# Kernel tuning notes

Hardware: AMD Instinct MI355X
Metric: run time of the kernel (lower is better)

The kernel has to match this reference:

```python
"""Hybrid diffusion / flow-matching backbone layer over latent tokens (parallel head groups).

Inputs:
  x      (BATCH, SEQ, D_MODEL)      noisy latent tokens on a GRID_W-wide latent grid
  c      (BATCH, D_MODEL)           conditioning vector (timestep + pooled condition)
  ctx    (BATCH, CTX_LEN, D_MODEL)  context tokens (un-noised prefix of the same trunk)
  c_ctx  (D_MODEL,)                 learned constant modulation vector for context tokens
  + per-layer weights (leading DEPTH axis) and a final RMSNorm gain.
Output:
  (BATCH, SEQ, D_MODEL) latent stream after DEPTH layers and the final RMSNorm.

Each layer: adaLN-modulated RMSNorm -> ONE combined input projection whose columns are
partitioned between two head groups (differential attention with 2-D axial rotary;
2-D neighbourhood attention with relative-position bias), each with its own SiLU gate path
-> concatenation over head groups -> ONE output projection -> adaLN-gated residual.
Latent queries attend (in one softmax) to their latent keys plus all context keys.
"""
import math
import jax, jax.numpy as jnp
from jax import lax
import numpy as np

D_MODEL = 2048
BATCH = 4
SEQ = 8192
DEPTH = 1

GRID_W = 64
CTX_LEN = 256
MIX_WIDTH = D_MODEL
DA_HEADS = 8
DA_QK_DIM = 64
DA_V_DIM = 2 * DA_QK_DIM
DA_WIDTH = DA_HEADS * DA_V_DIM
NA_HEADS = 8
NA_HEAD_DIM = 128
NA_WIDTH = NA_HEADS * NA_HEAD_DIM
NA_WIN_ROWS = 8
NA_WIN_COLS = 16
Q_BLOCK = 128
ROPE_BASE = 10000.0
NORM_EPS = 1e-6
SUBLN_EPS = 1e-5
IN_COLS = 4 * DA_WIDTH + 4 * NA_WIDTH
NA_OFF = 4 * DA_WIDTH


def rmsnorm(x, g, eps=NORM_EPS):
    xf = x.astype(jnp.float32)
    y = xf * lax.rsqrt(jnp.mean(xf * xf, axis=-1, keepdims=True) + eps)
    return (y * g.astype(jnp.float32)).astype(x.dtype)


def rope_1d(x, pos):
    half = x.shape[-1] // 2
    inv_freq = ROPE_BASE ** (-jnp.arange(half, dtype=jnp.float32) / half)
    ang = pos.astype(jnp.float32)[:, None] * inv_freq[None, :]
    cos = jnp.cos(ang).astype(x.dtype)
    sin = jnp.sin(ang).astype(x.dtype)
    x1, x2 = x[..., :half], x[..., half:]
    return jnp.concatenate([x1 * cos - x2 * sin, x2 * cos + x1 * sin], axis=-1)


def axial_rope(x, row_pos, col_pos):
    a = x.shape[-1] // 2
    return jnp.concatenate([rope_1d(x[..., :a], row_pos), rope_1d(x[..., a:], col_pos)], axis=-1)


def diff_attention(q, k, v, k_ctx, v_ctx, row_pos, col_pos, lam, subln_g, lambda_init):
    B, S, _ = q.shape
    n_ctx = k_ctx.shape[1]
    split_qk = lambda t, n: t.reshape(B, n, DA_HEADS, 2, DA_QK_DIM).transpose(0, 2, 3, 1, 4)
    split_v = lambda t, n: t.reshape(B, n, DA_HEADS, DA_V_DIM).transpose(0, 2, 1, 3)
    qh = axial_rope(split_qk(q, S), row_pos, col_pos) * (DA_QK_DIM ** -0.5)
    kh = axial_rope(split_qk(k, S), row_pos, col_pos)
    k_all = jnp.concatenate([kh, split_qk(k_ctx, n_ctx)], axis=3)
    v_all = jnp.concatenate([split_v(v, S), split_v(v_ctx, n_ctx)], axis=2)
    nb = S // Q_BLOCK
    q_blocks = jnp.moveaxis(qh.reshape(B, DA_HEADS, 2, nb, Q_BLOCK, DA_QK_DIM), 3, 0)

    def block(qb):
        s = jnp.einsum('bhiqd,bhikd->bhiqk', qb, k_all).astype(jnp.float32)
        p = jax.nn.softmax(s, axis=-1)
        attn = p[:, :, 0] - lam * p[:, :, 1]
        return jnp.einsum('bhqk,bhkd->bhqd', attn.astype(v_all.dtype), v_all)

    out = lax.map(block, q_blocks)
    out = out.transpose(1, 0, 3, 2, 4).reshape(B, S, DA_HEADS, DA_V_DIM)
    out = rmsnorm(out, subln_g, SUBLN_EPS) * (1.0 - lambda_init)
    return out.reshape(B, S, DA_WIDTH)


def neighbourhood_attention(q, k, v, k_ctx, v_ctx, rpb_l, rows):
    B, S, _ = q.shape
    n_ctx = k_ctx.shape[1]
    kr = min(NA_WIN_ROWS, rows)
    kc = min(NA_WIN_COLS, GRID_W)
    grid = lambda t: t.reshape(B, rows, GRID_W, NA_HEADS, NA_HEAD_DIM).transpose(0, 3, 1, 2, 4)
    qg = grid(q) * (NA_HEAD_DIM ** -0.5)
    kg = grid(k)
    vg = grid(v)
    kcx = k_ctx.reshape(B, n_ctx, NA_HEADS, NA_HEAD_DIM).transpose(0, 2, 1, 3)
    vcx = v_ctx.reshape(B, n_ctx, NA_HEADS, NA_HEAD_DIM).transpose(0, 2, 1, 3)
    j = np.arange(GRID_W)
    c0 = np.clip(j - kc // 2, 0, GRID_W - kc)
    col_idx_np = c0[:, None] + np.arange(kc)[None, :]
    col_off_np = col_idx_np - j[:, None] + (NA_WIN_COLS - 1)
    col_idx = jnp.asarray(col_idx_np, dtype=jnp.int32)
    bias_cols = rpb_l[:, :, jnp.asarray(col_off_np, dtype=jnp.int32)]
    n_win = kr * kc

    def row_block(args):
        r, q_row = args
        r0 = jnp.clip(r - kr // 2, 0, rows - kr)
        k_band = lax.dynamic_slice_in_dim(kg, r0, kr, axis=2)
        v_band = lax.dynamic_slice_in_dim(vg, r0, kr, axis=2)
        k_win = k_band[:, :, :, col_idx]
        v_win = v_band[:, :, :, col_idx]
        row_off = r0 + jnp.arange(kr, dtype=jnp.int32) - r + (NA_WIN_ROWS - 1)
        bias = jnp.transpose(bias_cols[:, row_off], (0, 2, 1, 3))
        s_win = jnp.einsum('bhqd,bhrqcd->bhqrc', q_row, k_win).astype(jnp.float32) + bias.astype(jnp.float32)
        s_ctx = jnp.einsum('bhqd,bhcd->bhqc', q_row, kcx).astype(jnp.float32)
        s = jnp.concatenate([s_win.reshape(B, NA_HEADS, GRID_W, n_win), s_ctx], axis=-1)
        p = jax.nn.softmax(s, axis=-1).astype(v.dtype)
        p_win = p[..., :n_win].reshape(B, NA_HEADS, GRID_W, kr, kc)
        return (jnp.einsum('bhqrc,bhrqcd->bhqd', p_win, v_win)
                + jnp.einsum('bhqc,bhcd->bhqd', p[..., n_win:], vcx))

    out = lax.map(row_block, (jnp.arange(rows, dtype=jnp.int32), jnp.moveaxis(qg, 2, 0)))
    return out.transpose(1, 0, 3, 2, 4).reshape(B, S, NA_WIDTH)


def setup_inputs(seed: int = 0) -> dict:
    key = jax.random.key(seed)
    ks = jax.random.split(key, 16)
    f32 = jnp.float32
    nrm = lambda k, shape, s: jax.random.normal(k, shape, f32) * s
    return {
        "x": nrm(ks[0], (BATCH, SEQ, D_MODEL), 1.0),
        "c": nrm(ks[1], (BATCH, D_MODEL), 1.0),
        "ctx": nrm(ks[2], (BATCH, CTX_LEN, D_MODEL), 1.0),
        "c_ctx": nrm(ks[3], (D_MODEL,), 1.0),
        "norm_g": 1.0 + nrm(ks[4], (DEPTH, D_MODEL), 0.02),
        "w_mod": nrm(ks[5], (DEPTH, D_MODEL, 3 * D_MODEL), 0.5 * D_MODEL ** -0.5),
        "b_mod": nrm(ks[6], (DEPTH, 3 * D_MODEL), 0.02),
        "w_in": nrm(ks[7], (DEPTH, D_MODEL, IN_COLS), D_MODEL ** -0.5),
        "w_out": nrm(ks[8], (DEPTH, MIX_WIDTH, D_MODEL), MIX_WIDTH ** -0.5),
        "lam_q1": nrm(ks[9], (DEPTH, DA_QK_DIM), 0.1),
        "lam_k1": nrm(ks[10], (DEPTH, DA_QK_DIM), 0.1),
        "lam_q2": nrm(ks[11], (DEPTH, DA_QK_DIM), 0.1),
        "lam_k2": nrm(ks[12], (DEPTH, DA_QK_DIM), 0.1),
        "subln_g": 1.0 + nrm(ks[13], (DEPTH, DA_V_DIM), 0.02),
        "rpb": nrm(ks[14], (DEPTH, NA_HEADS, 2 * NA_WIN_ROWS - 1, 2 * NA_WIN_COLS - 1), 0.1),
        "final_g": 1.0 + nrm(ks[15], (D_MODEL,), 0.02),
    }


def reference(x, c, ctx, c_ctx, norm_g, w_mod, b_mod, w_in, w_out, lam_q1, lam_k1, lam_q2, lam_k2, subln_g, rpb, final_g):
    B, S, _ = x.shape
    rows = S // GRID_W
    t = jnp.arange(S, dtype=jnp.int32)
    row_pos = t // GRID_W
    col_pos = t % GRID_W
    h = x
    for layer in range(DEPTH):
        lambda_init = 0.8 - 0.6 * math.exp(-0.3 * layer)
        wm, bm, wi = w_mod[layer], b_mod[layer], w_in[layer]
        shift, scale, gate = jnp.split(jax.nn.silu(c) @ wm + bm, 3, axis=-1)
        shift_c, scale_c = jnp.split(jax.nn.silu(c_ctx) @ wm[:, :2 * D_MODEL] + bm[:2 * D_MODEL], 2, axis=-1)
        hx = rmsnorm(h, norm_g[layer]) * (1.0 + scale[:, None]) + shift[:, None]
        hc = rmsnorm(ctx, norm_g[layer]) * (1.0 + scale_c) + shift_c
        proj = hx @ wi
        qa, ka, va, ga, qb, kb, vb, gb = jnp.split(proj, 8, axis=-1)
        ka_c, va_c = jnp.split(hc @ wi[:, DA_WIDTH:3 * DA_WIDTH], 2, axis=-1)
        kb_c, vb_c = jnp.split(hc @ wi[:, NA_OFF + NA_WIDTH:NA_OFF + 3 * NA_WIDTH], 2, axis=-1)
        lq1, lk1 = lam_q1[layer].astype(jnp.float32), lam_k1[layer].astype(jnp.float32)
        lq2, lk2 = lam_q2[layer].astype(jnp.float32), lam_k2[layer].astype(jnp.float32)
        lam = jnp.exp(jnp.sum(lq1 * lk1)) - jnp.exp(jnp.sum(lq2 * lk2)) + lambda_init
        oa = diff_attention(qa, ka, va, ka_c, va_c, row_pos, col_pos, lam, subln_g[layer], lambda_init)
        oa = oa * jax.nn.silu(ga)
        ob = neighbourhood_attention(qb, kb, vb, kb_c, vb_c, rpb[layer], rows) * jax.nn.silu(gb)
        mixed = jnp.concatenate([oa, ob], axis=-1) @ w_out[layer]
        h = h + gate[:, None] * mixed
    return rmsnorm(h, final_g)
```

## Files before the change

kernel.hip:

```cpp
#include <hip/hip_runtime.h>
#include <hip/hip_cooperative_groups.h>
#include <cstdio>
#include <cstdint>
namespace cg = cooperative_groups;

#define LAS __attribute__((address_space(3)))
typedef unsigned short bf16_t;
typedef short bf16x8 __attribute__((ext_vector_type(8)));
typedef short s16x4 __attribute__((ext_vector_type(4)));
typedef float f32x4 __attribute__((ext_vector_type(4)));
typedef float f32x16 __attribute__((ext_vector_type(16)));
typedef unsigned u32x4 __attribute__((ext_vector_type(4)));

constexpr int DM = 2048, NB = 4, SEQ = 8192, CTX = 256, NTOK = NB * SEQ, NCTX = NB * CTX, INC = 8192, SKV = SEQ + CTX;
constexpr float LOG2E = 1.4426950408889634f;
constexpr float C2A = 0.125f * LOG2E;
constexpr float C2B = 0.08838834764831845f * LOG2E;
constexpr size_t MiB = 1u << 20;
constexpr size_t WS_MOD = 0, WS_LAM = 128 * 1024, WS_ROPE = 192 * 1024, WS_WIN = 1 * MiB, WS_WOUT = 33 * MiB, WS_HX = 48 * MiB;
constexpr size_t WS_QA = 192 * MiB, WS_KA = 256 * MiB, WS_VA = 328 * MiB, WS_QB = 400 * MiB, WS_KB = 464 * MiB, WS_VB = 536 * MiB;
constexpr size_t WS_G = 608 * MiB, WS_MIX = 736 * MiB, WS_END = 864 * MiB;
constexpr int LDS_BYTES = 136192;

__device__ __forceinline__ unsigned cvtpk(float lo, float hi) { unsigned r; asm volatile("v_cvt_pk_bf16_f32 %0, %1, %2" : "=v"(r) : "v"(lo), "v"(hi)); return r; }
__device__ __forceinline__ float bf2f(bf16_t v) { return __uint_as_float((unsigned)v << 16); }
__device__ __forceinline__ float silu_f(float v) { return v * __builtin_amdgcn_rcpf(1.f + __builtin_amdgcn_exp2f(-v * LOG2E)); }
__device__ __forceinline__ float wave_sum(float v) {
#pragma unroll
    for (int o = 1; o < 64; o <<= 1) v += __shfl_xor(v, o);
    return v;
}

namespace pg8 {
constexpr int BM = 256, BK = 64, HALF = 128, HTB = HALF * BK * 2, NXCD = 8, WGM = 8;
__host__ __device__ __forceinline__ int lds_byte(int r, int c) { const int st = (r >> 4) * 2 + (c >> 5), rr = r & 15, cc = c & 31, ob = rr * 64 + cc * 2; return st * 1024 + (ob ^ (((ob >> 9) & 1) << 5)); }
__host__ __device__ __forceinline__ void stage_rc(int b, int& R, int& C) { const int st = b / 1024, sb = b % 1024, swz = sb ^ (((sb >> 9) & 1) << 5); R = (st >> 1) * 16 + swz / 64; C = (st & 1) * 32 + (swz % 64) / 2; }
__host__ __device__ __forceinline__ int perm32(int rho) { const int n = rho >> 4, i = rho & 15; return 8 * (i >> 2) + 4 * n + (i & 3); }
__host__ __device__ __forceinline__ int perm32inv(int q) { return 16 * ((q >> 2) & 1) + 4 * (q >> 3) + (q & 3); }
struct Unit { int pm, pn; };
struct Gemm { const bf16_t* A; const bf16_t* Bt; int K; };

struct Order {
    int nM, nN, nwg, G, c, nX;
    __device__ void init(int nM_, int nN_, int G_, int c_, int nX_) { nM = nM_; nN = nN_; nwg = nM * nN; G = G_; c = c_; nX = nX_; }
    __device__ bool next(int i, Unit& u) const {
        const int L = i * G + c; if (L >= nwg + nX) return false;
        if (L >= nwg) { const int e = L - nwg; u.pm = nM + (e >> 4); const int q = e & 15; u.pn = q < 8 ? 4 + q : 12 + q; return true; }
        int wgid = L; { const int q = nwg / NXCD, r = nwg % NXCD, xcd = wgid % NXCD, off = wgid / NXCD; wgid = (xcd < r ? xcd * (q + 1) : r * (q + 1) + (xcd - r) * q) + off; }
        const int nig = WGM * nN, gid = wgid / nig, fm = gid * WGM, gsz = (nM - fm) < WGM ? (nM - fm) : WGM;
        u.pm = fm + ((wgid % nig) % gsz); u.pn = (wgid % nig) / gsz; return true;
    }
};

template <class Epi>
__device__ __forceinline__ void gemm_phase(LAS unsigned char* lds, const Gemm g, const Order& S, const Epi& E) {
    int tid = threadIdx.x; asm volatile("" : "+v"(tid));
    const int wid = __builtin_amdgcn_readfirstlane(tid >> 6), lane = tid & 63, wr = wid >> 2, wc = wid & 3, fr = lane & 15, fq = lane >> 4;
    const int K = g.K, nt = K / BK;
    unsigned voffA[2], voffB[2];
#pragma unroll
    for (int i = 0; i < 2; ++i) { int R, C; stage_rc(tid * 16 + i * 8192, R, C); const int Rb = (R & ~31) + perm32(R & 31);
        voffA[i] = (unsigned)(R * K + C) * 2u; voffB[i] = (unsigned)(Rb * K + C) * 2u; }
    const size_t kstep = (size_t)(BK * 2);
    const size_t hstep = (size_t)HALF * K * 2;
    const size_t tstep = 2 * hstep;
    const unsigned ldsw = (unsigned)wid * 1024u;
    const int aoff = lds_byte(wr * 64 + fr, fq * 8), boff = lds_byte(wc * 32 + fr, fq * 8);
#define PG8_SA(b, h) (((b) * 2 + (h)) * HTB)
#define PG8_SB(b, h) ((4 + (b) * 2 + (h)) * HTB)
#define PG8_STAGE(bufoff, gbase, voff) do { _Pragma("unroll") for (int _i = 0; _i < 2; ++_i) \
        __builtin_amdgcn_global_load_lds((const unsigned*)((const char*)(gbase) + (voff)[_i]), (LAS unsigned*)(lds + (bufoff) + ldsw + _i * 8192), 16, 0, 0); } while (0)
#define PG8_LDA(dst, b, h) do { _Pragma("unroll") for (int m = 0; m < 4; ++m) _Pragma("unroll") for (int k = 0; k < 2; ++k) dst[m][k] = *(const LAS bf16x8*)(lds + PG8_SA(b, h) + aoff + m * 2048 + k * 1024); } while (0)
#define PG8_LDB(dst, b, h) do { _Pragma("unroll") for (int n = 0; n < 2; ++n) _Pragma("unroll") for (int k = 0; k < 2; ++k) dst[n][k] = *(const LAS bf16x8*)(lds + PG8_SB(b, h) + boff + n * 2048 + k * 1024); } while (0)
#define PG8_MMA(ai, bj, At, Bt) do { __builtin_amdgcn_s_setprio(1); _Pragma("unroll") for (int m = 0; m < 4; ++m) _Pragma("unroll") for (int n = 0; n < 2; ++n) _Pragma("unroll") for (int k = 0; k < 2; ++k) \
        acc[ai][bj][m][n] = __builtin_amdgcn_mfma_f32_16x16x32_bf16(Bt[n][k], At[m][k], acc[ai][bj][m][n], 0, 0, 0); __builtin_amdgcn_s_setprio(0); } while (0)
#define PG8_WAIT_V(n) asm volatile("s_waitcnt vmcnt(" #n ")" ::: "memory")
#define PG8_WAIT_L(n) asm volatile("s_waitcnt lgkmcnt(" #n ")" ::: "memory")
#define PG8_BAR __builtin_amdgcn_s_barrier()
#define PG8_SCHED __builtin_amdgcn_sched_barrier(0)
    Unit cur, nxt; int ui = 0;
    if (!S.next(0, cur)) return;
    f32x4 acc[2][2][4][2];
#pragma unroll
    for (int a = 0; a < 2; ++a)
#pragma unroll
        for (int b = 0; b < 2; ++b)
#pragma unroll
            for (int m = 0; m < 4; ++m)
#pragma unroll
                for (int n = 0; n < 2; ++n) acc[a][b][m][n] = (f32x4){0.f, 0.f, 0.f, 0.f};
    bf16x8 At[4][2], B0[2][2], B1[2][2];
    const char* cA = (const char*)g.A + (size_t)cur.pm * tstep; const char* cB = (const char*)g.Bt + (size_t)cur.pn * tstep;
    PG8_STAGE(PG8_SB(0, 0), cB, voffB); PG8_STAGE(PG8_SB(0, 1), cB + hstep, voffB); PG8_STAGE(PG8_SA(0, 0), cA, voffA); PG8_STAGE(PG8_SA(0, 1), cA + hstep, voffA);
    if (wr == 1) PG8_BAR;
    PG8_WAIT_V(2); PG8_BAR;
    PG8_STAGE(PG8_SB(1, 0), cB + kstep, voffB); PG8_STAGE(PG8_SA(1, 0), cA + kstep, voffA); PG8_STAGE(PG8_SB(1, 1), cB + hstep + kstep, voffB);
    PG8_WAIT_V(6); PG8_BAR;
    for (;;) {
        const bool has_next = S.next(ui + 1, nxt);
        const char* nA = has_next ? (const char*)g.A + (size_t)nxt.pm * tstep : cA; const char* nB = has_next ? (const char*)g.Bt + (size_t)nxt.pn * tstep : cB;
        for (int t = 0; t < nt; t += 2) {
            const bool last = (t == nt - 2);
            const char* a1 = cA + (size_t)(t + 1) * kstep;
            const char* a2 = last ? nA : cA + (size_t)(t + 2) * kstep; const char* b2 = last ? nB : cB + (size_t)(t + 2) * kstep;
            const char* a3 = a2 + kstep; const char* b3 = b2 + kstep;
            PG8_LDB(B0, 0, 0); PG8_LDB(B1, 0, 1); PG8_SCHED; PG8_LDA(At, 0, 0); PG8_STAGE(PG8_SA(1, 1), a1 + hstep, voffA);
            PG8_WAIT_V(8); PG8_WAIT_L(0); PG8_BAR; PG8_MMA(0, 0, At, B0); PG8_MMA(0, 1, At, B1); PG8_BAR; PG8_SCHED;
            PG8_LDA(At, 0, 1); PG8_STAGE(PG8_SB(0, 0), b2, voffB); PG8_STAGE(PG8_SB(0, 1), b2 + hstep, voffB); PG8_STAGE(PG8_SA(0, 0), a2, voffA);
            PG8_WAIT_V(8); PG8_WAIT_L(0); PG8_BAR; PG8_MMA(1, 0, At, B0); PG8_MMA(1, 1, At, B1); PG8_BAR; PG8_SCHED;
            PG8_LDB(B0, 1, 0); PG8_LDB(B1, 1, 1); PG8_SCHED; PG8_LDA(At, 1, 0); PG8_STAGE(PG8_SA(0, 1), a2 + hstep, voffA);
            PG8_WAIT_V(8); PG8_WAIT_L(0); PG8_BAR; PG8_MMA(0, 0, At, B0); PG8_MMA(0, 1, At, B1); PG8_BAR; PG8_SCHED;
            PG8_LDA(At, 1, 1); PG8_STAGE(PG8_SB(1, 0), b3, voffB); PG8_STAGE(PG8_SB(1, 1), b3 + hstep, voffB); PG8_STAGE(PG8_SA(1, 0), a3, voffA);
            PG8_WAIT_V(8); PG8_WAIT_L(0); PG8_BAR; PG8_MMA(1, 0, At, B0); PG8_MMA(1, 1, At, B1); PG8_BAR; PG8_SCHED;
        }
        if (wr == 0) PG8_BAR;
        E(acc, cur, wr, wc, fr, fq);
        if (!has_next) break;
#pragma unroll
        for (int a = 0; a < 2; ++a)
#pragma unroll
            for (int b = 0; b < 2; ++b)
#pragma unroll
                for (int m = 0; m < 4; ++m)
#pragma unroll
                    for (int n = 0; n < 2; ++n) acc[a][b][m][n] = (f32x4){0.f, 0.f, 0.f, 0.f};
        cur = nxt; cA = nA; cB = nB; ++ui;
        if (wr == 1) PG8_BAR;
    }
    PG8_WAIT_V(0);
    PG8_BAR;
#undef PG8_SA
#undef PG8_SB
#undef PG8_STAGE
#undef PG8_LDA
#undef PG8_LDB
#undef PG8_MMA
#undef PG8_WAIT_V
#undef PG8_WAIT_L
#undef PG8_BAR
#undef PG8_SCHED
}
}

struct EpiIn {
    static constexpr bool PERM = true;
    bf16_t *QA, *KA, *VA, *QB, *KB, *VB, *G; const float* rope;
    __device__ __forceinline__ void operator()(const f32x4 (&acc)[2][2][4][2], const pg8::Unit& u, int wr, int wc, int fr, int fq) const {
        const int type = u.pn >> 2, hb = (u.pn & 3) * 2;
        const bool isctx = u.pm >= 128;
        const int b = isctx ? u.pm - 128 : (u.pm >> 5);
        const int sbase = (isctx ? SEQ : (u.pm & 31) * 256) + wr * 64 + fr;
        const int dcol = wc * 32 + 8 * fq;
        if (type == 3 || type == 7) {
            bf16_t* gp = G + ((size_t)b * SEQ + sbase) * DM + (type == 7 ? 1024 : 0) + hb * 128 + dcol;
#pragma unroll
            for (int ai = 0; ai < 2; ++ai)
#pragma unroll
                for (int m = 0; m < 4; ++m)
#pragma unroll
                    for (int bj = 0; bj < 2; ++bj) {
                        const f32x4 v0 = acc[ai][bj][m][0], v1 = acc[ai][bj][m][1];
                        u32x4 w; w.x = cvtpk(silu_f(v0[0]), silu_f(v0[1])); w.y = cvtpk(silu_f(v0[2]), silu_f(v0[3]));
                        w.z = cvtpk(silu_f(v1[0]), silu_f(v1[1])); w.w = cvtpk(silu_f(v1[2]), silu_f(v1[3]));
                        *(u32x4*)(gp + (size_t)(ai * 128 + m * 16) * DM + bj * 128) = w;
                    }
            return;
        }
        bf16_t* base; int SK; float sc = 1.f;
        switch (type) {
            case 0: base = QA; SK = SEQ; sc = C2A; break;
            case 1: base = KA; SK = SKV; break;
            case 2: base = VA; SK = SKV; break;
            case 4: base = QB; SK = SEQ; sc = C2B; break;
            case 5: base = KB; SK = SKV; break;
            default: base = VB; SK = SKV; break;
        }
        const bool dorope = (type <= 1) && !isctx;
        bf16_t* op = base + ((size_t)(b * 8 + hb) * SK + sbase) * 128 + dcol;
        const size_t hstride = (size_t)SK * 128;
#pragma unroll
        for (int ai = 0; ai < 2; ++ai)
#pragma unroll
            for (int m = 0; m < 4; ++m) {
                f32x4 cs0 = {1.f, 0.f, 1.f, 0.f}, cs1 = {1.f, 0.f, 1.f, 0.f};
                if (dorope) { const int s = sbase + ai * 128 + m * 16; const int pos = (wc & 1) ? (s & 63) : (s >> 6);
                    const f32x4* rp = (const f32x4*)(rope + (size_t)(pos * 16 + 4 * fq) * 2); cs0 = rp[0]; cs1 = rp[1]; }
#pragma unroll
                for (int bj = 0; bj < 2; ++bj) {
                    const f32x4 x1 = acc[ai][bj][m][0], x2 = acc[ai][bj][m][1];
                    f32x4 y1, y2;
                    y1[0] = x1[0] * cs0[0] - x2[0] * cs0[1]; y2[0] = x2[0] * cs0[0] + x1[0] * cs0[1];
                    y1[1] = x1[1] * cs0[2] - x2[1] * cs0[3]; y2[1] = x2[1] * cs0[2] + x1[1] * cs0[3];
                    y1[2] = x1[2] * cs1[0] - x2[2] * cs1[1]; y2[2] = x2[2] * cs1[0] + x1[2] * cs1[1];
                    y1[3] = x1[3] * cs1[2] - x2[3] * cs1[3]; y2[3] = x2[3] * cs1[2] + x1[3] * cs1[3];
                    y1 = y1 * sc; y2 = y2 * sc;
                    u32x4 w; w.x = cvtpk(y1[0], y1[1]); w.y = cvtpk(y1[2], y1[3]); w.z = cvtpk(y2[0], y2[1]); w.w = cvtpk(y2[2], y2[3]);
                    *(u32x4*)(op + (size_t)(ai * 128 + m * 16) * 128 + bj * hstride) = w;
                }
            }
    }
};
struct EpiOut {
    static constexpr bool PERM = true;
    const float* x; const float* mod; float* out;
    __device__ __forceinline__ void operator()(const f32x4 (&acc)[2][2][4][2], const pg8::Unit& u, int wr, int wc, int fr, int fq) const {
        const int row0 = u.pm * 256 + wr * 64 + fr, b = u.pm >> 5, col0 = u.pn * 256 + wc * 32 + 8 * fq;
        f32x4 gv[2][2];
#pragma unroll
        for (int bj = 0; bj < 2; ++bj)
#pragma unroll
            for (int n = 0; n < 2; ++n) gv[bj][n] = *(const f32x4*)(mod + b * 6144 + 4096 + col0 + bj * 128 + 4 * n);
#pragma unroll
        for (int ai = 0; ai < 2; ++ai)
#pragma unroll
            for (int m = 0; m < 4; ++m) {
                const size_t ro = (size_t)(row0 + ai * 128 + m * 16) * DM + col0;
#pragma unroll
                for (int bj = 0; bj < 2; ++bj) {
                    const f32x4 x0 = *(const f32x4*)(x + ro + bj * 128), x1 = *(const f32x4*)(x + ro + bj * 128 + 4);
                    *(f32x4*)(out + ro + bj * 128) = x0 + gv[bj][0] * acc[ai][bj][m][0];
                    *(f32x4*)(out + ro + bj * 128 + 4) = x1 + gv[bj][1] * acc[ai][bj][m][1];
                }
            }
    }
};

#define KSWZ(row, colB) ((row) * 256 + ((colB) ^ (((row) & 7) << 4)))
#define SBAR() __builtin_amdgcn_sched_barrier(0)
__device__ __forceinline__ int crow(int r, int hi) { return (r & 3) + 8 * (r >> 2) + 4 * hi; }
__device__ __forceinline__ int v_st(int k, int c) { const int kk = (k & ~0xC) | ((k & 4) << 1) | ((k & 8) >> 1); return ((kk >> 3) * 4 + (c >> 5)) * 512 + ((kk & 7) * 32 + (c & 31)) * 2; }
__device__ __forceinline__ int v_rd_base(int lane) { return ((lane & 3) << 3) | (((lane >> 2) & 3) << 6) | (((lane >> 4) & 1) << 5) | (((lane >> 5) & 1) << 8); }
constexpr int v_rd_off(int d0, int ks, int half) { return d0 * 512 + ks * 4096 + half * 2048; }
template <int OFF> __device__ __forceinline__ s16x4 tr_read(int vb) {
    s16x4 r; asm volatile("ds_read_b64_tr_b16 %0, %1 offset:%2" : "=&v"(r) : "v"(vb), "i"(OFF) : "memory"); return r;
}
template <int D0> __device__ __forceinline__ void pv_one(f32x16& od, int vb, bf16x8 pa0, bf16x8 pa1, bf16x8 pa2, bf16x8 pa3) {
    const s16x4 l0 = tr_read<v_rd_off(D0, 0, 0)>(vb), h0 = tr_read<v_rd_off(D0, 0, 1)>(vb), l1 = tr_read<v_rd_off(D0, 1, 0)>(vb), h1 = tr_read<v_rd_off(D0, 1, 1)>(vb);
    const s16x4 l2 = tr_read<v_rd_off(D0, 2, 0)>(vb), h2 = tr_read<v_rd_off(D0, 2, 1)>(vb), l3 = tr_read<v_rd_off(D0, 3, 0)>(vb), h3 = tr_read<v_rd_off(D0, 3, 1)>(vb);
    asm volatile("s_waitcnt lgkmcnt(0)" ::: "memory"); SBAR();
#define PK(L, H) (bf16x8){L[0], L[1], L[2], L[3], H[0], H[1], H[2], H[3]}
    od = __builtin_amdgcn_mfma_f32_32x32x16_bf16(pa0, PK(l0, h0), od, 0, 0, 0);
    od = __builtin_amdgcn_mfma_f32_32x32x16_bf16(pa1, PK(l1, h1), od, 0, 0, 0);
    od = __builtin_amdgcn_mfma_f32_32x32x16_bf16(pa2, PK(l2, h2), od, 0, 0, 0);
    od = __builtin_amdgcn_mfma_f32_32x32x16_bf16(pa3, PK(l3, h3), od, 0, 0, 0);
#undef PK
}

template <int NMAP, int D0> __device__ __forceinline__ void pv_all(f32x16 (&o)[NMAP][4], int vb, const bf16x8 (&pa)[NMAP][4]) {
    const s16x4 l0 = tr_read<v_rd_off(D0, 0, 0)>(vb), h0 = tr_read<v_rd_off(D0, 0, 1)>(vb), l1 = tr_read<v_rd_off(D0, 1, 0)>(vb), h1 = tr_read<v_rd_off(D0, 1, 1)>(vb);
    const s16x4 l2 = tr_read<v_rd_off(D0, 2, 0)>(vb), h2 = tr_read<v_rd_off(D0, 2, 1)>(vb), l3 = tr_read<v_rd_off(D0, 3, 0)>(vb), h3 = tr_read<v_rd_off(D0, 3, 1)>(vb);
    asm volatile("s_waitcnt lgkmcnt(0)" ::: "memory"); SBAR();
#define PK(L, H) (bf16x8){L[0], L[1], L[2], L[3], H[0], H[1], H[2], H[3]}
    const bf16x8 v0 = PK(l0, h0), v1 = PK(l1, h1), v2 = PK(l2, h2), v3 = PK(l3, h3);
#undef PK
#pragma unroll
    for (int mp = 0; mp < NMAP; ++mp) o[mp][D0] = __builtin_amdgcn_mfma_f32_32x32x16_bf16(pa[mp][0], v0, o[mp][D0], 0, 0, 0);
#pragma unroll
    for (int mp = 0; mp < NMAP; ++mp) o[mp][D0] = __builtin_amdgcn_mfma_f32_32x32x16_bf16(pa[mp][1], v1, o[mp][D0], 0, 0, 0);
#pragma unroll
    for (int mp = 0; mp < NMAP; ++mp) o[mp][D0] = __builtin_amdgcn_mfma_f32_32x32x16_bf16(pa[mp][2], v2, o[mp][D0], 0, 0, 0);
#pragma unroll
    for (int mp = 0; mp < NMAP; ++mp) o[mp][D0] = __builtin_amdgcn_mfma_f32_32x32x16_bf16(pa[mp][3], v3, o[mp][D0], 0, 0, 0);
}

struct AttnP { const bf16_t *QA, *KA, *VA, *QB, *KB, *VB, *G; bf16_t* MIX; const float *subln_g, *rpb, *lam; };

template <int MODE, bool FAST>
__device__ __forceinline__ int attn_item(const AttnP& a, int b, int h, int blk, char* lds) {
    constexpr int NMAP = MODE == 0 ? 2 : 1, KD0 = MODE == 0 ? 4 : 8, NT = MODE == 0 ? SKV / 64 : 16;
    constexpr float THR = 8.f;
    int tid = threadIdx.x; asm volatile("" : "+v"(tid));
    const int wid = __builtin_amdgcn_readfirstlane(tid >> 6), lane = tid & 63, r32 = lane & 31, hi = lane >> 5;
    char* V_lds = lds; char* K_lds = lds + 32768;
    float* wsf = (float*)(lds + 65536) + wid * 64;
    float* rpbz = (float*)(lds + 65536 + 2048);
    float* rpbs = rpbz + 128;
    char* Qw = lds + 70656 + wid * 8192;
    const size_t bh = (size_t)(b * 8 + h);
    const int qrow = 4 * blk + (wid >> 1), half = wid & 1;
    const int qtok = MODE == 0 ? blk * 256 + wid * 32 : qrow * 64 + half * 32;
    const int ulo = min(max(4 * blk - 4, 0), 116), r0w = min(max(qrow - 4, 0), 120);
    {
        const bf16_t* Qg = (MODE == 0 ? a.QA : a.QB) + (bh * SEQ + qtok) * 128;
#pragma unroll
        for (int i = 0; i < 8; ++i) { const int row = i * 4 + (lane >> 4), c16 = lane & 15;
            const bf16x8 qv = *(const bf16x8*)(Qg + (size_t)row * 128 + c16 * 8);
            *(bf16x8*)(Qw + KSWZ(row, c16 * 16)) = qv; }
    }
    const char* Kh = (const char*)((MODE == 0 ? a.KA : a.KB) + bh * SKV * 128);
    const char* Vh = (const char*)((MODE == 0 ? a.VA : a.VB) + bh * SKV * 128);
    unsigned voffK, voffV;
    {
        const int krow = 4 * wid + (lane >> 4), kch = (lane & 15) ^ (krow & 7);
        voffK = (unsigned)(krow * 256 + kch * 16);
        const int sub = 2 * wid + (lane >> 5), kk = (sub >> 2) * 8 + ((lane & 31) >> 2), cblk = sub & 3;
        const int kreal = kk;
        voffV = (unsigned)(kreal * 256 + (cblk * 32 + (lane & 3) * 8) * 2);
    }
    const int vb0 = (int)(uintptr_t)V_lds + v_rd_base(lane);
    int koff[4];
#pragma unroll
    for (int i = 0; i < 4; ++i) koff[i] = r32 * 256 + (((2 * i + hi) ^ (r32 & 7)) << 4);
    if (MODE == 1) { for (int i = tid; i < 768; i += 512) { const int k = i - 128; rpbz[i] = (k >= 0 && k < 465) ? a.rpb[h * 465 + k] * LOG2E : 0.f; } }
    f32x16 negm0 = f32x16{}, negm1 = f32x16{};
    if (MODE == 1 && FAST) { const int j = half * 32 + r32, c0 = min(max(j - 8, 0), 48);
#pragma unroll
        for (int r = 0; r < 16; ++r) { const int kc = crow(r, hi); negm0[r] = ((unsigned)(kc - c0) < 16u) ? 0.f : -1e30f; negm1[r] = ((unsigned)(kc + 32 - c0) < 16u) ? 0.f : -1e30f; } }
    f32x16 o[NMAP][4]; float m_reg[NMAP], l_reg[NMAP];
#pragma unroll
    for (int mp = 0; mp < NMAP; ++mp) { m_reg[mp] = -1e30f; l_reg[mp] = 0.f;
#pragma unroll
        for (int d = 0; d < 4; ++d) o[mp][d] = f32x16{}; }
#define TROW(t) (MODE == 0 ? (t) * 64 : ((t) < 4 ? SEQ + (t) * 64 : (ulo + (t) - 4) * 64))
#define STAGE(t, bi) do { const size_t g0_ = (size_t)TROW(t) * 256; _Pragma("unroll") for (int ii_ = 0; ii_ < 2; ++ii_) { \
        __builtin_amdgcn_global_load_lds((const unsigned*)(Kh + g0_ + ii_ * 8192 + voffK), (LAS unsigned*)((LAS unsigned char*)K_lds + (bi) * 16384 + wid * 1024 + ii_ * 8192), 16, 0, 0); \
        __builtin_amdgcn_global_load_lds((const unsigned*)(Vh + g0_ + ii_ * 8192 + voffV), (LAS unsigned*)((LAS unsigned char*)V_lds + (bi) * 16384 + wid * 1024 + ii_ * 8192), 16, 0, 0); } } while (0)
    STAGE(0, 0);
    asm volatile("s_waitcnt vmcnt(0) lgkmcnt(0)" ::: "memory");
    __syncthreads();
#pragma nounroll
    for (int t = 0; t < NT; ++t) {
        const int cur = t & 1;
        if (t + 1 < NT) STAGE(t + 1, cur ^ 1);
        bool active = true; int br = 0;
        if (MODE == 1 && t >= 4) { br = ulo + t - 4; active = (br >= r0w) && (br <= r0w + 7); }
        if (active) {
            const char* Kc = K_lds + cur * 16384; const int vb = vb0 + cur * 16384;
            bf16x8 pa[NMAP][4];
#pragma unroll
            for (int mp = 0; mp < NMAP; ++mp) {
                SBAR();
                f32x16 p0 = f32x16{}, p1 = f32x16{};
                if (MODE == 1 && FAST && t >= 4) { p0 = negm0; p1 = negm1; }
#pragma unroll
                for (int d0 = 0; d0 < KD0; ++d0) { const int dd = (MODE == 0 ? mp * 4 : 0) + d0; const int off = koff[dd & 3] + (dd >> 2) * 128;
                    const bf16x8 k0 = *(const bf16x8*)(Kc + off); const bf16x8 k1 = *(const bf16x8*)(Kc + off + 8192);
                    const bf16x8 qf = *(const bf16x8*)(Qw + off);
                    p0 = __builtin_amdgcn_mfma_f32_32x32x16_bf16(k0, qf, p0, 0, 0, 0);
                    p1 = __builtin_amdgcn_mfma_f32_32x32x16_bf16(k1, qf, p1, 0, 0, 0);
                    if ((d0 & 1) == 1) SBAR(); }
                if (MODE == 1 && FAST && t >= 4) {
                    const float* bp = rpbs + (br - qrow + 7) * 31 + 15 - (half * 32 + r32) + 4 * hi;
#pragma unroll
                    for (int r = 0; r < 16; ++r) { p0[r] += bp[(r & 3) + 8 * (r >> 2)]; p1[r] += bp[32 + (r & 3) + 8 * (r >> 2)]; }
                }
                if (MODE == 1 && !FAST && t >= 4) {
                    const int j = half * 32 + r32, c0 = min(max(j - 8, 0), 48);
                    const float* bp = rpbs + (br - qrow + 7) * 31 + 15 - j;
#pragma unroll
                    for (int r = 0; r < 16; ++r) { const int kc = crow(r, hi); const bool ok = (unsigned)(kc - c0) < 16u; const float bv = bp[ok ? kc : j];
                        p0[r] = ok ? p0[r] + bv : -1e30f; }
#pragma unroll
                    for (int r = 0; r < 16; ++r) { const int kc = 32 + crow(r, hi); const bool ok = (unsigned)(kc - c0) < 16u; const float bv = bp[ok ? kc : j];
                        p1[r] = ok ? p1[r] + bv : -1e30f; }
                }
                float alpha = 1.f;
                if (FAST) {
                    float psa = 0.f, psb = 0.f;
#pragma unroll
                    for (int r = 0; r < 16; ++r) { p0[r] = __builtin_amdgcn_exp2f(p0[r]); psa += p0[r]; }
#pragma unroll
                    for (int r = 0; r < 16; ++r) { p1[r] = __builtin_amdgcn_exp2f(p1[r]); psb += p1[r]; }
                    l_reg[mp] += psa + psb;
                } else {
                float pmax = p0[0];
#pragma unroll
                for (int r = 1; r < 16; ++r) pmax = fmaxf(pmax, p0[r]);
#pragma unroll
                for (int r = 0; r < 16; ++r) pmax = fmaxf(pmax, p1[r]);
                { auto rr = __builtin_amdgcn_permlane32_swap(__float_as_uint(pmax), __float_as_uint(pmax), false, false);
                  pmax = fmaxf(__uint_as_float(rr[0]), __uint_as_float(rr[1])); }
                float mn = m_reg[mp];
                if (!__all(pmax - m_reg[mp] <= THR)) { mn = fmaxf(m_reg[mp], pmax); alpha = __builtin_amdgcn_exp2f(m_reg[mp] - mn); m_reg[mp] = mn; }
                float ps = 0.f;
#pragma unroll
                for (int r = 0; r < 16; ++r) { p0[r] = __builtin_amdgcn_exp2f(p0[r] - mn); ps += p0[r]; }
#pragma unroll
                for (int r = 0; r < 16; ++r) { p1[r] = __builtin_amdgcn_exp2f(p1[r] - mn); ps += p1[r]; }
                { auto rr = __builtin_amdgcn_permlane32_swap(__float_as_uint(ps), __float_as_uint(ps), false, false);
                  ps = __uint_as_float(rr[0]) + __uint_as_float(rr[1]); }
                l_reg[mp] = l_reg[mp] * alpha + ps;
                }
#define PK4(P, BASE, OUT) do { u32x4 w = {cvtpk(P[BASE + 0], P[BASE + 1]), cvtpk(P[BASE + 2], P[BASE + 3]), cvtpk(P[BASE + 4], P[BASE + 5]), cvtpk(P[BASE + 6], P[BASE + 7])}; \
    OUT = *reinterpret_cast<bf16x8*>(&w); } while (0)
                PK4(p0, 0, pa[mp][0]); PK4(p0, 8, pa[mp][1]); PK4(p1, 0, pa[mp][2]); PK4(p1, 8, pa[mp][3]);
#undef PK4
                if (!FAST && __any(alpha < 1.f)) {
                    if (hi == 0) wsf[r32] = alpha;
                    asm volatile("s_waitcnt lgkmcnt(0)" ::: "memory");
#pragma unroll
                    for (int r = 0; r < 16; ++r) { const float al = wsf[crow(r, hi)];
#pragma unroll
                        for (int d = 0; d < 4; ++d) o[mp][d][r] *= al; }
                }
            }
            SBAR();
            pv_all<NMAP, 0>(o, vb, pa); pv_all<NMAP, 1>(o, vb, pa); pv_all<NMAP, 2>(o, vb, pa); pv_all<NMAP, 3>(o, vb, pa);
        }
        asm volatile("s_waitcnt vmcnt(0)" ::: "memory");
        __syncthreads();
    }
#undef TROW
#undef STAGE
    if (FAST) {
        bool bad = false;
#pragma unroll
        for (int mp = 0; mp < NMAP; ++mp) { auto rr = __builtin_amdgcn_permlane32_swap(__float_as_uint(l_reg[mp]), __float_as_uint(l_reg[mp]), false, false);
            l_reg[mp] = __uint_as_float(rr[0]) + __uint_as_float(rr[1]); bad = bad || !(l_reg[mp] <= 1.0e30f); }
        if (lane == 0) rpbz[wid] = __any(bad) ? 1.f : 0.f;
        __syncthreads();
        float anyb = 0.f;
#pragma unroll
        for (int w = 0; w < 8; ++w) anyb += rpbz[w];
        __syncthreads();
        if (anyb != 0.f) return 1;
    }
    const float lam = MODE == 0 ? a.lam[0] : 0.f;
    if (hi == 0) { wsf[r32] = 1.f / l_reg[0]; if (MODE == 0) wsf[32 + r32] = lam / l_reg[NMAP - 1]; }
    asm volatile("s_waitcnt lgkmcnt(0)" ::: "memory");
    const size_t obase = ((size_t)b * SEQ + qtok) * DM + (MODE == 0 ? 0 : 1024) + h * 128 + r32;
    float sg[4];
#pragma unroll
    for (int d = 0; d < 4; ++d) sg[d] = MODE == 0 ? a.subln_g[d * 32 + r32] * 0.8f : 1.f;
#pragma unroll
    for (int r = 0; r < 16; ++r) {
        const int cr = crow(r, hi);
        const float ra = wsf[cr];
        float v[4];
        if (MODE == 0) {
            const float rb = wsf[32 + cr];
            float ss = 0.f;
#pragma unroll
            for (int d = 0; d < 4; ++d) { v[d] = o[0][d][r] * ra - o[NMAP - 1][d][r] * rb; ss += v[d] * v[d]; }
            ss += __shfl_xor(ss, 1); ss += __shfl_xor(ss, 2); ss += __shfl_xor(ss, 4); ss += __shfl_xor(ss, 8); ss += __shfl_xor(ss, 16);
            const float rstd = rsqrtf(ss * (1.f / 128.f) + 1e-5f);
#pragma unroll
            for (int d = 0; d < 4; ++d) v[d] *= rstd * sg[d];
        } else {
#pragma unroll
            for (int d = 0; d < 4; ++d) v[d] = o[0][d][r] * ra;
        }
        const size_t ro = obase + (size_t)cr * DM;
#pragma unroll
        for (int d = 0; d < 4; ++d) { const float gg = bf2f(a.G[ro + d * 32]); a.MIX[ro + d * 32] = (bf16_t)(cvtpk(v[d] * gg, 0.f) & 0xffffu); }
    }
    return 0;
}

struct Params {
    const float *x, *c, *ctx, *c_ctx, *norm_g, *w_mod, *b_mod, *w_in, *w_out, *lq1, *lk1, *lq2, *lk2, *subln_g, *rpb, *final_g;
    float* out; unsigned char* ws;
};

__device__ __forceinline__ void transpose_item(const float* W, int K, int N, bf16_t* WT, LAS float* scr, int item, int lane, int perm_below) {
    const int nblk = N / 32, kb = item / nblk, nb = item % nblk, k0 = 64 * kb, n0 = 32 * nb;
#pragma unroll 8
    for (int i = 0; i < 32; ++i) { const int kk = 2 * i + (lane >> 5); scr[kk * 33 + (lane & 31)] = W[(size_t)(k0 + kk) * N + n0 + (lane & 31)]; }
    asm volatile("s_waitcnt lgkmcnt(0)" ::: "memory");
    const int c = lane & 7; const bool pr = n0 < perm_below;
#pragma unroll
    for (int j = 0; j < 4; ++j) { const int n = (lane >> 3) + 8 * j; const int ns = pr ? pg8::perm32inv(n) : n; const LAS float* s = scr + (8 * c) * 33 + ns;
        u32x4 o; o.x = cvtpk(s[0 * 33], s[1 * 33]); o.y = cvtpk(s[2 * 33], s[3 * 33]); o.z = cvtpk(s[4 * 33], s[5 * 33]); o.w = cvtpk(s[6 * 33], s[7 * 33]);
        *(u32x4*)(WT + (size_t)(n0 + n) * K + k0 + 8 * c) = o; }
    asm volatile("s_waitcnt lgkmcnt(0)" ::: "memory");
}

__global__ void __launch_bounds__(512, 2) fwd_megakernel(Params p) {
    extern __shared__ __attribute__((aligned(16))) unsigned char lds[];
    cg::grid_group grid = cg::this_grid();
    const int bid = blockIdx.x, G = gridDim.x;
#define TIDS() int tid = threadIdx.x; asm volatile("" : "+v"(tid)); const int lane = tid & 63, wid = __builtin_amdgcn_readfirstlane(tid >> 6); (void)lane; (void)wid;
#define WSPTRS() unsigned char* ws = p.ws; asm volatile("" : "+s"(ws)); \
    float* mod = (float*)(ws + WS_MOD); float* lamp = (float*)(ws + WS_LAM); float* rope = (float*)(ws + WS_ROPE); \
    bf16_t* WinT = (bf16_t*)(ws + WS_WIN); bf16_t* WoutT = (bf16_t*)(ws + WS_WOUT); bf16_t* HX = (bf16_t*)(ws + WS_HX); \
    bf16_t* QA = (bf16_t*)(ws + WS_QA); bf16_t* KA = (bf16_t*)(ws + WS_KA); bf16_t* VA = (bf16_t*)(ws + WS_VA); \
    bf16_t* QB = (bf16_t*)(ws + WS_QB); bf16_t* KB = (bf16_t*)(ws + WS_KB); bf16_t* VB = (bf16_t*)(ws + WS_VB); \
    bf16_t* GB = (bf16_t*)(ws + WS_G); bf16_t* MIX = (bf16_t*)(ws + WS_MIX); \
    (void)mod; (void)lamp; (void)rope; (void)WinT; (void)WoutT; (void)HX; (void)QA; (void)KA; (void)VA; (void)QB; (void)KB; (void)VB; (void)GB; (void)MIX;
    { WSPTRS(); TIDS();
    if (bid < 192) {
        const int cgp = bid % 12, kc = bid / 12;
        float* sl = (float*)lds;
        for (int i = tid; i < 640; i += 512) { const int bb = i >> 7, k = kc * 128 + (i & 127); const float v = bb < 4 ? p.c[bb * DM + k] : p.c_ctx[k]; sl[i] = v / (1.f + expf(-v)); }
        __syncthreads();
        const int col = cgp * 512 + tid;
        float a0 = 0.f, a1 = 0.f, a2 = 0.f, a3 = 0.f, a4 = 0.f;
        const float* wp = p.w_mod + (size_t)(kc * 128) * 6144 + col;
#pragma unroll 8
        for (int k = 0; k < 128; ++k) { const float w = wp[(size_t)k * 6144]; a0 += sl[k] * w; a1 += sl[128 + k] * w; a2 += sl[256 + k] * w; a3 += sl[384 + k] * w; a4 += sl[512 + k] * w; }
        if (kc == 0) { const float bm = p.b_mod[col]; a0 += bm; a1 += bm; a2 += bm; a3 += bm; a4 += bm; }
        atomicAdd(mod + col, a0); atomicAdd(mod + 6144 + col, a1); atomicAdd(mod + 2 * 6144 + col, a2); atomicAdd(mod + 3 * 6144 + col, a3); atomicAdd(mod + 4 * 6144 + col, a4);
        __syncthreads();
    } else if (bid < 196) {
        const int idx = (bid - 192) * 512 + tid, pos = idx >> 4, i = idx & 15;
        const float inv = powf(10000.f, -(float)i / 16.f), ang = (float)pos * inv;
        rope[2 * idx] = cosf(ang); rope[2 * idx + 1] = sinf(ang);
    } else if (bid == 196 && wid == 0) {
        const float d1 = wave_sum(p.lq1[lane] * p.lk1[lane]), d2 = wave_sum(p.lq2[lane] * p.lk2[lane]);
        if (lane == 0) lamp[0] = expf(d1) - expf(d2) + 0.2f;
    }
    {
        LAS float* scr = (LAS float*)((LAS unsigned char*)lds + wid * 16384);
        const int gw = bid * 8 + wid, NGW = G * 8;
        constexpr int I_IN = (DM / 64) * (INC / 32), I_OUT = (DM / 64) * (DM / 32);
        for (int it = gw; it < I_IN + I_OUT; it += NGW) {
            if (it < I_IN) transpose_item(p.w_in, DM, INC, WinT, scr, it, lane, 2048);
            else transpose_item(p.w_out, DM, DM, WoutT, scr, it - I_IN, lane, 0);
        }
    }
    }
    grid.sync();

    { WSPTRS(); TIDS();
        const int gw = bid * 8 + wid, NGW = G * 8;
        for (int R = gw; R < NTOK + NCTX; R += NGW) {
            const float* src = R < NTOK ? p.x + (size_t)R * DM : p.ctx + (size_t)(R - NTOK) * DM;
            const float* mr = mod + (R < NTOK ? (R >> 13) : 4) * 6144;
            f32x4 v[8]; float ss = 0.f;
#pragma unroll
            for (int j = 0; j < 8; ++j) { v[j] = *(const f32x4*)(src + j * 256 + lane * 4); ss += (v[j].x * v[j].x + v[j].y * v[j].y) + (v[j].z * v[j].z + v[j].w * v[j].w); }
            const float rstd = rsqrtf(wave_sum(ss) * (1.f / DM) + 1e-6f);
            bf16_t* orow = HX + (size_t)R * DM;
#pragma unroll
            for (int j = 0; j < 8; ++j) { const int k = j * 256 + lane * 4;
                const f32x4 g4 = *(const f32x4*)(p.norm_g + k), sh = *(const f32x4*)(mr + k), sc4 = *(const f32x4*)(mr + 2048 + k);
                const f32x4 y = v[j] * rstd * g4 * (sc4 + 1.f) + sh;
                uint2 w; w.x = cvtpk(y.x, y.y); w.y = cvtpk(y.z, y.w); *(uint2*)(orow + k) = w; }
        }
    }
    grid.sync();

    { WSPTRS();
        pg8::Gemm g{HX, WinT, DM}; pg8::Order S; S.init(NTOK / 256, INC / 256, G, bid, 64);
        EpiIn E{QA, KA, VA, QB, KB, VB, GB, rope};
        pg8::gemm_phase<EpiIn>((LAS unsigned char*)lds, g, S, E);
    }
    grid.sync();

    { WSPTRS();
        AttnP ap{QA, KA, VA, QB, KB, VB, GB, MIX, p.subln_g, p.rpb, lamp};
        unsigned badmask = 0u; int it = 0;
        for (int L = bid; L < 1024; L += G, ++it) { const int xcd = L & 7, rest = L >> 3, blk = rest & 31, bh = xcd + 8 * (rest >> 5);
            if (attn_item<0, true>(ap, bh >> 3, bh & 7, blk, (char*)lds)) badmask |= 1u << (it & 31); }
        badmask = __builtin_amdgcn_readfirstlane(badmask);
        if (badmask) { it = 0;
            for (int L = bid; L < 1024; L += G, ++it) { const int xcd = L & 7, rest = L >> 3, blk = rest & 31, bh = xcd + 8 * (rest >> 5);
                if ((badmask >> (it & 31)) & 1u) attn_item<0, false>(ap, bh >> 3, bh & 7, blk, (char*)lds); } }
    }
    { WSPTRS();
        AttnP ap{QA, KA, VA, QB, KB, VB, GB, MIX, p.subln_g, p.rpb, lamp};
        unsigned badmask = 0u; int it = 0;
        for (int L = bid; L < 1024; L += G, ++it) { const int xcd = L & 7, rest = L >> 3, blk = rest & 31, bh = xcd + 8 * (rest >> 5);
            if (attn_item<1, true>(ap, bh >> 3, bh & 7, blk, (char*)lds)) badmask |= 1u << (it & 31); }
        badmask = __builtin_amdgcn_readfirstlane(badmask);
        if (badmask) { it = 0;
            for (int L = bid; L < 1024; L += G, ++it) { const int xcd = L & 7, rest = L >> 3, blk = rest & 31, bh = xcd + 8 * (rest >> 5);
                if ((badmask >> (it & 31)) & 1u) attn_item<1, false>(ap, bh >> 3, bh & 7, blk, (char*)lds); } }
    }
    grid.sync();

    { WSPTRS();
        pg8::Gemm g{MIX, WoutT, DM}; pg8::Order S; S.init(NTOK / 256, DM / 256, G, bid, 0);
        EpiOut E{p.x, mod, p.out};
        pg8::gemm_phase<EpiOut>((LAS unsigned char*)lds, g, S, E);
    }
    grid.sync();

    { TIDS();
        const int gw = bid * 8 + wid, NGW = G * 8;
        for (int R = gw; R < NTOK; R += NGW) {
            float* row = p.out + (size_t)R * DM;
            f32x4 v[8]; float ss = 0.f;
#pragma unroll
            for (int j = 0; j < 8; ++j) { v[j] = *(const f32x4*)(row + j * 256 + lane * 4); ss += (v[j].x * v[j].x + v[j].y * v[j].y) + (v[j].z * v[j].z + v[j].w * v[j].w); }
            const float rstd = rsqrtf(wave_sum(ss) * (1.f / DM) + 1e-6f);
#pragma unroll
            for (int j = 0; j < 8; ++j) { const int k = j * 256 + lane * 4; const f32x4 g4 = *(const f32x4*)(p.final_g + k); *(f32x4*)(row + k) = v[j] * rstd * g4; }
        }
    }
}

extern "C" void kernel_launch(void* const* d_in, const int* in_sizes, int n_in, void* d_out, int out_size, void* d_ws, size_t ws_size, hipStream_t stream) {
    static int grid_blocks = 0;
    if (grid_blocks == 0) {
        if (n_in != 16 || in_sizes[0] != NTOK * DM || out_size != NTOK * DM || ws_size < WS_END) {
            fprintf(stderr, "kernel_launch: shape mismatch (n_in %d in0 %d out %d ws %zu)\n", n_in, n_in > 0 ? in_sizes[0] : -1, out_size, ws_size); grid_blocks = -1; return; }
        int dev = 0, cus = 0, per_cu = 0;
        hipGetDevice(&dev);
        hipDeviceGetAttribute(&cus, hipDeviceAttributeMultiprocessorCount, dev);
        if (hipFuncSetAttribute((const void*)fwd_megakernel, hipFuncAttributeMaxDynamicSharedMemorySize, LDS_BYTES) != hipSuccess) { fprintf(stderr, "kernel_launch: hipFuncSetAttribute failed\n"); grid_blocks = -1; return; }
        hipOccupancyMaxActiveBlocksPerMultiprocessor(&per_cu, (const void*)fwd_megakernel, 512, LDS_BYTES);
        if (per_cu < 1) { fprintf(stderr, "kernel_launch: occupancy query returned %d\n", per_cu); per_cu = 1; }
        (void)hipGetLastError();
        grid_blocks = cus;
    }
    if (grid_blocks < 0) return;
    hipMemsetAsync((char*)d_ws + WS_MOD, 0, 128 * 1024, stream);
    Params p{};
    p.x = (const float*)d_in[0]; p.c = (const float*)d_in[1]; p.ctx = (const float*)d_in[2]; p.c_ctx = (const float*)d_in[3]; p.norm_g = (const float*)d_in[4];
    p.w_mod = (const float*)d_in[5]; p.b_mod = (const float*)d_in[6]; p.w_in = (const float*)d_in[7]; p.w_out = (const float*)d_in[8];
    p.lq1 = (const float*)d_in[9]; p.lk1 = (const float*)d_in[10]; p.lq2 = (const float*)d_in[11]; p.lk2 = (const float*)d_in[12];
    p.subln_g = (const float*)d_in[13]; p.rpb = (const float*)d_in[14]; p.final_g = (const float*)d_in[15];
    p.out = (float*)d_out; p.ws = (unsigned char*)d_ws;
    void* args[] = {&p};
    hipError_t e = hipLaunchCooperativeKernel((const void*)fwd_megakernel, dim3(grid_blocks), dim3(512), args, LDS_BYTES, stream);
    if (e != hipSuccess) fprintf(stderr, "cooperative launch failed: %s (grid %d)\n", hipGetErrorString(e), grid_blocks);
}
```

Baseline: 3.580 ms.

## Fuse final RMSNorm into output GEMM epilogue via cross-block row-sum exchange

The output projection now uses a fixed panel schedule in which each of the 256 blocks owns four 256-row tiles. In the epilogue each block computes partial row sums of squares of the residual, publishes them to a workspace exchange buffer and spins on a per-row-panel counter until all 8 column tiles have contributed. It then applies the final RMSNorm and gain directly before the single store. This removes a grid-wide sync and a full extra read/write pass over the fp32 output, at the cost of spin-wait coupling between blocks and a hard requirement of 256 CUs.

```diff
diff --git a/kernel.hip b/kernel.hip
--- a/kernel.hip
+++ b/kernel.hip
@@ -19,7 +19,7 @@
 constexpr size_t MiB = 1u << 20;
 constexpr size_t WS_MOD = 0, WS_LAM = 128 * 1024, WS_ROPE = 192 * 1024, WS_WIN = 1 * MiB, WS_WOUT = 33 * MiB, WS_HX = 48 * MiB;
 constexpr size_t WS_QA = 192 * MiB, WS_KA = 256 * MiB, WS_VA = 328 * MiB, WS_QB = 400 * MiB, WS_KB = 464 * MiB, WS_VB = 536 * MiB;
-constexpr size_t WS_G = 608 * MiB, WS_MIX = 736 * MiB, WS_END = 864 * MiB;
+constexpr size_t WS_G = 608 * MiB, WS_MIX = 736 * MiB, WS_XCH = 864 * MiB, WS_END = 866 * MiB;
 constexpr int LDS_BYTES = 136192;
 
 __device__ __forceinline__ unsigned cvtpk(float lo, float hi) { unsigned r; asm volatile("v_cvt_pk_bf16_f32 %0, %1, %2" : "=v"(r) : "v"(lo), "v"(hi)); return r; }
@@ -52,8 +52,10 @@
     }
 };
 
-template <class Epi>
-__device__ __forceinline__ void gemm_phase(LAS unsigned char* lds, const Gemm g, const Order& S, const Epi& E) {
+struct OrderPanel { int c; __device__ bool next(int i, Unit& u) const { if (i >= 4) return false; const int xcd = c & 7, j = c >> 3; u.pm = xcd * 4 + (j >> 3) + 32 * i; u.pn = j & 7; return true; } };
+
+template <class Epi, class Sched>
+__device__ __forceinline__ void gemm_phase(LAS unsigned char* lds, const Gemm g, const Sched& S, const Epi& E) {
     int tid = threadIdx.x; asm volatile("" : "+v"(tid));
     const int wid = __builtin_amdgcn_readfirstlane(tid >> 6), lane = tid & 63, wr = wid >> 2, wc = wid & 3, fr = lane & 15, fq = lane >> 4;
     const int K = g.K, nt = K / BK;
@@ -200,11 +202,12 @@
             }
     }
 };
-struct EpiOut {
+struct EpiOutNorm {
     static constexpr bool PERM = true;
-    const float* x; const float* mod; float* out;
-    __device__ __forceinline__ void operator()(const f32x4 (&acc)[2][2][4][2], const pg8::Unit& u, int wr, int wc, int fr, int fq) const {
+    const float* x; const float* mod; const float* fg; float* out; float* X; unsigned* cnt; LAS float* sc;
+    __device__ __forceinline__ void operator()(f32x4 (&acc)[2][2][4][2], const pg8::Unit& u, int wr, int wc, int fr, int fq) const {
         const int row0 = u.pm * 256 + wr * 64 + fr, b = u.pm >> 5, col0 = u.pn * 256 + wc * 32 + 8 * fq;
+        int tid = threadIdx.x; asm volatile("" : "+v"(tid));
         f32x4 gv[2][2];
 #pragma unroll
         for (int bj = 0; bj < 2; ++bj)
@@ -215,11 +218,50 @@
 #pragma unroll
             for (int m = 0; m < 4; ++m) {
                 const size_t ro = (size_t)(row0 + ai * 128 + m * 16) * DM + col0;
+                float s = 0.f;
 #pragma unroll
                 for (int bj = 0; bj < 2; ++bj) {
                     const f32x4 x0 = *(const f32x4*)(x + ro + bj * 128), x1 = *(const f32x4*)(x + ro + bj * 128 + 4);
-                    *(f32x4*)(out + ro + bj * 128) = x0 + gv[bj][0] * acc[ai][bj][m][0];
-                    *(f32x4*)(out + ro + bj * 128 + 4) = x1 + gv[bj][1] * acc[ai][bj][m][1];
+                    const f32x4 h0 = x0 + gv[bj][0] * acc[ai][bj][m][0], h1 = x1 + gv[bj][1] * acc[ai][bj][m][1];
+                    acc[ai][bj][m][0] = h0; acc[ai][bj][m][1] = h1;
+                    s += (h0.x * h0.x + h0.y * h0.y) + (h0.z * h0.z + h0.w * h0.w) + (h1.x * h1.x + h1.y * h1.y) + (h1.z * h1.z + h1.w * h1.w);
+                }
+                s += __shfl_xor(s, 16); s += __shfl_xor(s, 32);
+                if (fq == 0) sc[wc * 256 + ai * 128 + wr * 64 + m * 16 + fr] = s;
+            }
+        asm volatile("s_waitcnt lgkmcnt(0)" ::: "memory"); __builtin_amdgcn_s_barrier(); asm volatile("" ::: "memory");
+        if (tid < 256) X[((size_t)u.pm * 8 + u.pn) * 256 + tid] = (sc[tid] + sc[256 + tid]) + (sc[512 + tid] + sc[768 + tid]);
+        asm volatile("s_waitcnt vmcnt(0) lgkmcnt(0)" ::: "memory"); __builtin_amdgcn_s_barrier(); asm volatile("" ::: "memory");
+        if (tid == 0) {
+            unsigned* c = cnt + u.pm * 8;
+            __builtin_amdgcn_fence(__ATOMIC_RELEASE, "agent");
+            asm volatile("s_waitcnt vmcnt(0) lgkmcnt(0)" ::: "memory");
+            __hip_atomic_fetch_add(c, 1u, __ATOMIC_RELAXED, __HIP_MEMORY_SCOPE_AGENT);
+            while (__hip_atomic_load(c, __ATOMIC_RELAXED, __HIP_MEMORY_SCOPE_AGENT) < 8u) __builtin_amdgcn_s_sleep(1);
+            __builtin_amdgcn_fence(__ATOMIC_ACQUIRE, "agent");
+            asm volatile("s_waitcnt vmcnt(0) lgkmcnt(0)" ::: "memory");
+        }
+        __builtin_amdgcn_s_barrier(); asm volatile("" ::: "memory");
+        if (tid < 256) { float t = 0.f;
+#pragma unroll
+            for (int k = 0; k < 8; ++k) t += __hip_atomic_load(X + ((size_t)u.pm * 8 + k) * 256 + tid, __ATOMIC_RELAXED, __HIP_MEMORY_SCOPE_AGENT);
+            sc[1024 + tid] = rsqrtf(t * (1.f / DM) + 1e-6f); }
+        asm volatile("s_waitcnt lgkmcnt(0)" ::: "memory"); __builtin_amdgcn_s_barrier(); asm volatile("" ::: "memory");
+        f32x4 fv[2][2];
+#pragma unroll
+        for (int bj = 0; bj < 2; ++bj)
+#pragma unroll
+            for (int n = 0; n < 2; ++n) fv[bj][n] = *(const f32x4*)(fg + col0 + bj * 128 + 4 * n);
+#pragma unroll
+        for (int ai = 0; ai < 2; ++ai)
+#pragma unroll
+            for (int m = 0; m < 4; ++m) {
+                const size_t ro = (size_t)(row0 + ai * 128 + m * 16) * DM + col0;
+                const float r = sc[1024 + ai * 128 + wr * 64 + m * 16 + fr];
+#pragma unroll
+                for (int bj = 0; bj < 2; ++bj) {
+                    *(f32x4*)(out + ro + bj * 128) = acc[ai][bj][m][0] * r * fv[bj][0];
+                    *(f32x4*)(out + ro + bj * 128 + 4) = acc[ai][bj][m][1] * r * fv[bj][1];
                 }
             }
     }
@@ -533,7 +575,7 @@
     { WSPTRS();
         pg8::Gemm g{HX, WinT, DM}; pg8::Order S; S.init(NTOK / 256, INC / 256, G, bid, 64);
         EpiIn E{QA, KA, VA, QB, KB, VB, GB, rope};
-        pg8::gemm_phase<EpiIn>((LAS unsigned char*)lds, g, S, E);
+        pg8::gemm_phase<EpiIn, pg8::Order>((LAS unsigned char*)lds, g, S, E);
     }
     grid.sync();
 
@@ -560,23 +602,9 @@
     grid.sync();
 
     { WSPTRS();
-        pg8::Gemm g{MIX, WoutT, DM}; pg8::Order S; S.init(NTOK / 256, DM / 256, G, bid, 0);
-        EpiOut E{p.x, mod, p.out};
-        pg8::gemm_phase<EpiOut>((LAS unsigned char*)lds, g, S, E);
-    }
-    grid.sync();
-
-    { TIDS();
-        const int gw = bid * 8 + wid, NGW = G * 8;
-        for (int R = gw; R < NTOK; R += NGW) {
-            float* row = p.out + (size_t)R * DM;
-            f32x4 v[8]; float ss = 0.f;
-#pragma unroll
-            for (int j = 0; j < 8; ++j) { v[j] = *(const f32x4*)(row + j * 256 + lane * 4); ss += (v[j].x * v[j].x + v[j].y * v[j].y) + (v[j].z * v[j].z + v[j].w * v[j].w); }
-            const float rstd = rsqrtf(wave_sum(ss) * (1.f / DM) + 1e-6f);
-#pragma unroll
-            for (int j = 0; j < 8; ++j) { const int k = j * 256 + lane * 4; const f32x4 g4 = *(const f32x4*)(p.final_g + k); *(f32x4*)(row + k) = v[j] * rstd * g4; }
-        }
+        pg8::Gemm g{MIX, WoutT, DM}; pg8::OrderPanel S{bid};
+        EpiOutNorm E{p.x, mod, p.final_g, p.out, (float*)(ws + WS_XCH), (unsigned*)(ws + 126976), (LAS float*)((LAS unsigned char*)lds + 131072)};
+        pg8::gemm_phase<EpiOutNorm, pg8::OrderPanel>((LAS unsigned char*)lds, g, S, E);
     }
 }
 
@@ -592,6 +620,7 @@
         hipOccupancyMaxActiveBlocksPerMultiprocessor(&per_cu, (const void*)fwd_megakernel, 512, LDS_BYTES);
         if (per_cu < 1) { fprintf(stderr, "kernel_launch: occupancy query returned %d\n", per_cu); per_cu = 1; }
         (void)hipGetLastError();
+        if (cus != 256) { fprintf(stderr, "kernel_launch: built for a 256-CU device (got %d CUs)\n", cus); grid_blocks = -1; return; }
         grid_blocks = cus;
     }
     if (grid_blocks < 0) return;
```

New measurement: 3.568 ms. About the same (-0.3%).
